# Kernel optimization log

Measured on AMD Instinct MI355X. Metric: run time of the kernel, lower is better.

Reference implementation:

```python
import math
import numpy as np
import jax
import jax.numpy as jnp
from jax import lax

D_MODEL = 1024
BATCH = 2
SEQ = 8192
DEPTH = 4

N_A_LAYERS = DEPTH // 2
N_B_LAYERS = DEPTH - N_A_LAYERS

NSA_HEADS = 16
NSA_KV_HEADS = 4
NSA_GROUP = NSA_HEADS // NSA_KV_HEADS
HEAD_DIM = 64
CMP_BLOCK = 32
CMP_STRIDE = 16
SEL_BLOCK = 64
SEL_TOP_N = 16
WINDOW = 512
PHI_HIDDEN = 256
NSA_Q_W = NSA_HEADS * HEAD_DIM
NSA_KV_W = NSA_KV_HEADS * HEAD_DIM
NSA_IN_W = NSA_Q_W + 6 * NSA_KV_W + 3 * NSA_HEADS

DIFF_HEADS = 8
DIFF_QK_DIM = 64
DIFF_V_DIM = 128
DIFF_Q_W = DIFF_HEADS * 2 * DIFF_QK_DIM
DIFF_V_W = DIFF_HEADS * DIFF_V_DIM

ROT_DIM = HEAD_DIM // 4
ROPE_THETA = 500000.0

FFN_DIM = 2752
CONV_WIDTH = 3

Q_BLOCK = 128
EPS = 1e-6
NEG = -1e30
FORCE = 1e4


def rmsnorm(x, g):
    xf = x.astype(jnp.float32)
    y = xf * lax.rsqrt(jnp.mean(xf * xf, axis=-1, keepdims=True) + EPS)
    return (y * g.astype(jnp.float32)).astype(x.dtype)


def partial_rope(x, pos):
    half = ROT_DIM // 2
    inv = ROPE_THETA ** (-jnp.arange(half, dtype=jnp.float32) / half)
    ang = pos.astype(jnp.float32)[:, None] * inv[None, :]
    cos = jnp.cos(ang)[None, :, None, :].astype(x.dtype)
    sin = jnp.sin(ang)[None, :, None, :].astype(x.dtype)
    x1 = x[..., :half]
    x2 = x[..., half:ROT_DIM]
    return jnp.concatenate([x1 * cos - x2 * sin, x2 * cos + x1 * sin, x[..., ROT_DIM:]], axis=-1)


def masked_softmax(s, mask, axis=-1):
    s = jnp.where(mask, s.astype(jnp.float32), NEG)
    p = jax.nn.softmax(s, axis=axis)
    return jnp.where(mask, p, 0.0)


def compress(kv, pe, w1, b1, w2):
    B, S, Hk, d = kv.shape
    ch = kv.reshape(B, S // CMP_STRIDE, CMP_STRIDE, Hk, d)
    blocks = jnp.concatenate([ch[:, :-1], ch[:, 1:]], axis=2)
    blocks = blocks + pe[None, None, :, None, :]
    nc = blocks.shape[1]
    flat = blocks.transpose(0, 1, 3, 2, 4).reshape(B, nc, Hk, CMP_BLOCK * d)
    hid = jax.nn.gelu(flat @ w1 + b1)
    return hid @ w2


def nsa_mixer(h, w_in, w_out, phi_pe, phi_w1, phi_b1, phi_w2):
    B, S, _ = h.shape
    Hk, G, hd = NSA_KV_HEADS, NSA_GROUP, HEAD_DIM
    proj = h @ w_in
    q = proj[..., :NSA_Q_W].reshape(B, S, NSA_HEADS, hd)
    kv6 = proj[..., NSA_Q_W:NSA_Q_W + 6 * NSA_KV_W].reshape(B, S, 6, Hk, hd)
    kc, vc, ks, vs, kw, vw = (kv6[:, :, i] for i in range(6))
    gates = jax.nn.sigmoid(proj[..., NSA_Q_W + 6 * NSA_KV_W:].astype(jnp.float32)).astype(h.dtype)
    gates = gates.reshape(B, S, NSA_HEADS, 3)

    pos = jnp.arange(S)
    qr = partial_rope(q, pos)
    ks = partial_rope(ks, pos)
    kw = partial_rope(kw, pos)

    k_cmp = compress(kc, phi_pe[0], phi_w1[0], phi_b1[0], phi_w2[0])
    v_cmp = compress(vc, phi_pe[1], phi_w1[1], phi_b1[1], phi_w2[1])
    n_cmp = S // CMP_STRIDE - 1
    n_sel = S // SEL_BLOCK
    top_n = min(SEL_TOP_N, n_sel)
    cmp_end = jnp.arange(n_cmp) * CMP_STRIDE + CMP_BLOCK - 1
    ci = np.arange(n_cmp)[:, None]
    sj = np.arange(n_sel)[None, :]
    overlap = jnp.asarray(((ci * CMP_STRIDE < (sj + 1) * SEL_BLOCK)
                           & (ci * CMP_STRIDE + CMP_BLOCK > sj * SEL_BLOCK)).astype(np.float32))

    ks_blocks = ks.reshape(B, n_sel, SEL_BLOCK, Hk, hd).transpose(0, 3, 1, 2, 4)
    vs_blocks = vs.reshape(B, n_sel, SEL_BLOCK, Hk, hd).transpose(0, 3, 1, 2, 4)
    kw_pad = jnp.pad(kw, ((0, 0), (WINDOW, 0), (0, 0), (0, 0)))
    vw_pad = jnp.pad(vw, ((0, 0), (WINDOW, 0), (0, 0), (0, 0)))
    scale = HEAD_DIM ** -0.5
    b_ix = jnp.arange(B)[:, None, None, None]
    h_ix = jnp.arange(Hk)[None, None, :, None]
    blk = jnp.arange(n_sel)

    def block_fn(i):
        qs = i * Q_BLOCK
        t = qs + jnp.arange(Q_BLOCK)
        qb = lax.dynamic_slice_in_dim(q, qs, Q_BLOCK, axis=1).reshape(B, Q_BLOCK, Hk, G, hd)
        qrb = lax.dynamic_slice_in_dim(qr, qs, Q_BLOCK, axis=1).reshape(B, Q_BLOCK, Hk, G, hd)
        gb = lax.dynamic_slice_in_dim(gates, qs, Q_BLOCK, axis=1).reshape(B, Q_BLOCK, Hk, G, 3)

        s_c = jnp.einsum('bqkgd,bckd->bqkgc', qb, k_cmp) * scale
        m_c = cmp_end[None, :] <= t[:, None]
        p_c = masked_softmax(s_c, m_c[None, :, None, None, :])
        o_c = jnp.einsum('bqkgc,bckd->bqkgd', p_c.astype(v_cmp.dtype), v_cmp)

        imp = jnp.einsum('bqkgc,cn->bqkn', p_c, overlap)
        cur = t // SEL_BLOCK
        valid = blk[None, :] <= cur[:, None]
        forced = (blk[None, :] == 0) | (blk[None, :] == cur[:, None]) | (blk[None, :] == cur[:, None] - 1)
        imp = jnp.where(valid[None, :, None, :],
                        jnp.where(forced[None, :, None, :], FORCE, imp), NEG)
        _, idx = lax.top_k(imp, top_n)

        k_sel = ks_blocks[b_ix, h_ix, idx]
        v_sel = vs_blocks[b_ix, h_ix, idx]
        s_s = jnp.einsum('bqkgd,bqknjd->bqkgnj', qrb, k_sel) * scale
        tok = idx[..., None] * SEL_BLOCK + jnp.arange(SEL_BLOCK)
        m_s = tok <= t[None, :, None, None, None]
        p_s = masked_softmax(s_s, m_s[:, :, :, None], axis=(-2, -1))
        o_s = jnp.einsum('bqkgnj,bqknjd->bqkgd', p_s.astype(v_sel.dtype), v_sel)

        kwb = lax.dynamic_slice_in_dim(kw_pad, qs, Q_BLOCK + WINDOW, axis=1)
        vwb = lax.dynamic_slice_in_dim(vw_pad, qs, Q_BLOCK + WINDOW, axis=1)
        kpos = qs - WINDOW + jnp.arange(Q_BLOCK + WINDOW)
        m_w = (kpos[None, :] <= t[:, None]) & (kpos[None, :] > t[:, None] - WINDOW) & (kpos[None, :] >= 0)
        s_w = jnp.einsum('bqkgd,bwkd->bqkgw', qrb, kwb) * scale
        p_w = masked_softmax(s_w, m_w[None, :, None, None, :])
        o_w = jnp.einsum('bqkgw,bwkd->bqkgd', p_w.astype(vwb.dtype), vwb)

        o = gb[..., 0:1] * o_c + gb[..., 1:2] * o_s + gb[..., 2:3] * o_w
        return o.reshape(B, Q_BLOCK, NSA_Q_W)

    out = lax.map(block_fn, jnp.arange(S // Q_BLOCK))
    out = out.transpose(1, 0, 2, 3).reshape(B, S, NSA_Q_W)
    return out @ w_out


def shared_kv(x, kv_norm_g, kv_w):
    B, S, _ = x.shape
    hkv = rmsnorm(x, kv_norm_g)
    kv = hkv @ kv_w
    k = kv[..., :DIFF_Q_W].reshape(B, S, DIFF_HEADS * 2, DIFF_QK_DIM)
    k = partial_rope(k, jnp.arange(S)).reshape(B, S, DIFF_HEADS, 2, DIFF_QK_DIM)
    v = kv[..., DIFF_Q_W:].reshape(B, S, DIFF_HEADS, DIFF_V_DIM)
    return k, v


def diff_mixer(h, w_q, lam_vec, subln_g, w_out, k, v, lam_init):
    B, S, _ = h.shape
    q = (h @ w_q).reshape(B, S, DIFF_HEADS * 2, DIFF_QK_DIM)
    q = partial_rope(q, jnp.arange(S)).reshape(B, S, DIFF_HEADS, 2, DIFF_QK_DIM)
    lv = lam_vec.astype(jnp.float32)
    lam = jnp.exp(jnp.sum(lv[0] * lv[1])) - jnp.exp(jnp.sum(lv[2] * lv[3])) + lam_init
    scale = DIFF_QK_DIM ** -0.5
    kpos = jnp.arange(S)

    def block_fn(i):
        qs = i * Q_BLOCK
        t = qs + jnp.arange(Q_BLOCK)
        qb = lax.dynamic_slice_in_dim(q, qs, Q_BLOCK, axis=1)
        s = jnp.einsum('bqhcd,bkhcd->bhcqk', qb, k) * scale
        mask = kpos[None, :] <= t[:, None]
        p = masked_softmax(s, mask[None, None, None])
        a = p[:, :, 0] - lam * p[:, :, 1]
        return jnp.einsum('bhqk,bkhd->bqhd', a.astype(v.dtype), v)

    o = lax.map(block_fn, jnp.arange(S // Q_BLOCK))
    o = jnp.moveaxis(o, 0, 1).reshape(B, S, DIFF_HEADS, DIFF_V_DIM)
    o = rmsnorm(o, subln_g) * (1.0 - lam_init)
    return o.reshape(B, S, DIFF_V_W) @ w_out


def conv_glu_ffn(h, w_in, conv_w, conv_b, w_out):
    S = h.shape[1]
    u = h @ w_in
    up = jnp.pad(u, ((0, 0), (CONV_WIDTH - 1, 0), (0, 0)))
    c = conv_b
    for tap in range(CONV_WIDTH):
        c = c + up[:, tap:tap + S] * conv_w[tap]
    gate = c[..., :FFN_DIM]
    val = c[..., FFN_DIM:]
    return (jax.nn.silu(gate) * val) @ w_out


def setup_inputs(seed: int = 0) -> dict:
    key = jax.random.key(seed)
    ks = jax.random.split(key, 24)
    f32 = jnp.float32

    def nrm(k, shape, fan):
        return jax.random.normal(k, shape, f32) * (fan ** -0.5)

    def gain(k, shape):
        return 1.0 + 0.02 * jax.random.normal(k, shape, f32)

    NA, NB = N_A_LAYERS, N_B_LAYERS
    return {
        "x": jax.random.normal(ks[0], (BATCH, SEQ, D_MODEL), f32),
        "attn_norm_g": gain(ks[1], (DEPTH, D_MODEL)),
        "ffn_norm_g": gain(ks[2], (DEPTH, D_MODEL)),
        "nsa_w_in": nrm(ks[3], (NA, D_MODEL, NSA_IN_W), D_MODEL),
        "nsa_w_out": nrm(ks[4], (NA, NSA_Q_W, D_MODEL), NSA_Q_W),
        "nsa_phi_pe": 0.1 * jax.random.normal(ks[5], (NA, 2, CMP_BLOCK, HEAD_DIM), f32),
        "nsa_phi_w1": nrm(ks[6], (NA, 2, CMP_BLOCK * HEAD_DIM, PHI_HIDDEN), CMP_BLOCK * HEAD_DIM),
        "nsa_phi_b1": 0.02 * jax.random.normal(ks[7], (NA, 2, PHI_HIDDEN), f32),
        "nsa_phi_w2": nrm(ks[8], (NA, 2, PHI_HIDDEN, HEAD_DIM), PHI_HIDDEN),
        "kv_norm_g": gain(ks[9], (D_MODEL,)),
        "kv_w": nrm(ks[10], (D_MODEL, DIFF_Q_W + DIFF_V_W), D_MODEL),
        "diff_w_q": nrm(ks[11], (NB, D_MODEL, DIFF_Q_W), D_MODEL),
        "diff_lambda": 0.1 * jax.random.normal(ks[12], (NB, 4, DIFF_QK_DIM), f32),
        "diff_subln_g": gain(ks[13], (NB, DIFF_V_DIM)),
        "diff_w_out": nrm(ks[14], (NB, DIFF_V_W, D_MODEL), DIFF_V_W),
# ... rest of the reference not shown
```

## Files before the change

kernel.hip:

```cpp
#include <hip/hip_runtime.h>
#include <hip/hip_cooperative_groups.h>
#include <math.h>
#include <stdint.h>
#include <stdio.h>
namespace cg = cooperative_groups;

#ifndef ONE_LAUNCH
#define ONE_LAUNCH 1
#endif

typedef unsigned short u16;
typedef __attribute__((ext_vector_type(8))) short bf16x8;
typedef __attribute__((ext_vector_type(16))) float f32x16;
typedef __bf16 bf2_t __attribute__((ext_vector_type(2)));
typedef float f2_t __attribute__((ext_vector_type(2)));
typedef unsigned v4u __attribute__((ext_vector_type(4)));
typedef unsigned v2u __attribute__((ext_vector_type(2)));
#define DI __device__ __forceinline__

#define MFMA(a, b, c) __builtin_amdgcn_mfma_f32_32x32x16_bf16((a), (b), (c), 0, 0, 0)
typedef __attribute__((ext_vector_type(4))) float f32x4;
#define MFMA16(a, b, c) __builtin_amdgcn_mfma_f32_16x16x32_bf16((a), (b), (c), 0, 0, 0)

constexpr int T_ = 16384, S_ = 8192, D_ = 1024;
constexpr int LDP = 2608;
constexpr int FF = 2752, FF2 = 5504;
constexpr float SC = 0.125f * 1.4426950408889634f;

constexpr size_t OFF_WNI = 0;
constexpr size_t OFF_WNO = OFF_WNI + 2ull * 2608 * 1024 * 2;
constexpr size_t OFF_WP1 = OFF_WNO + 2ull * 1024 * 1024 * 2;
constexpr size_t OFF_WP2 = OFF_WP1 + 4ull * 256 * 2048 * 2;
constexpr size_t OFF_WKV = OFF_WP2 + 4ull * 64 * 256 * 2;
constexpr size_t OFF_WDQ = OFF_WKV + 2048ull * 1024 * 2;
constexpr size_t OFF_WDO = OFF_WDQ + 2ull * 1024 * 1024 * 2;
constexpr size_t OFF_WFI = OFF_WDO + 2ull * 1024 * 1024 * 2;
constexpr size_t OFF_WFO = OFF_WFI + 4ull * 5504 * 1024 * 2;
constexpr size_t OFF_ROPE = OFF_WFO + 4ull * 1024 * 2752 * 2;
constexpr size_t OFF_CB = OFF_ROPE + 8192ull * 16 * 4;
constexpr size_t OFF_BAR = OFF_CB + 4096;
constexpr size_t OFF_H = OFF_BAR + 16384;
constexpr size_t OFF_SKVK = OFF_H + (size_t)T_ * 1024 * 2;
constexpr size_t OFF_SKVV = OFF_SKVK + (size_t)T_ * 1024 * 2;
constexpr size_t OFF_XB = OFF_SKVV + (size_t)T_ * 1024 * 2;
constexpr size_t OFF_SSQ = OFF_XB + (size_t)T_ * 1024 * 2;
constexpr size_t OFF_BIG = OFF_SSQ + (size_t)T_ * 8 * 4;
constexpr size_t OFF_PROJ = OFF_BIG;
constexpr size_t OFF_KSF = OFF_PROJ + (size_t)T_ * LDP * 2;
constexpr size_t OFF_KWF = OFF_KSF + (size_t)T_ * 256 * 2;
constexpr size_t OFF_VSF = OFF_KWF + (size_t)T_ * 256 * 2;
constexpr size_t OFF_VWF = OFF_VSF + (size_t)T_ * 256 * 2;
constexpr size_t OFF_HID = OFF_VWF + (size_t)T_ * 256 * 2;
constexpr size_t OFF_KCF = OFF_HID + 2ull * 4096 * 256 * 2;
constexpr size_t OFF_VCF = OFF_KCF + 2ull * 4 * 512 * 64 * 2;
constexpr size_t OFF_ACT = OFF_BIG;
constexpr size_t OFF_HALO = OFF_ACT + (size_t)T_ * 2752 * 2;
constexpr size_t OFF_Q = OFF_BIG;
constexpr size_t OFF_KVRAW = OFF_Q + (size_t)T_ * 1024 * 2;
constexpr size_t WS_NEEDED = OFF_VCF + 2ull * 4 * 512 * 64 * 2;

struct Params {
  const float* in[20];
  float* out;
  char* ws;
};

enum { OP_PREP = 0, OP_NORM, OP_NSA_IN, OP_NSA_PACK, OP_NSA_CMP2, OP_NSA_ATTN, OP_OUTPROJ, OP_FFN1, OP_CONV, OP_FFN2,
       OP_FIX, OP_KVQ_NORM, OP_KVQ_GEMM, OP_KV_PACK, OP_DIFF_ATTN, OP_DIFF_COMB, OP_DQ_GEMM, OP_FINAL };
struct Step { int op, layer, aux; };
#define FFN_STEPS(l) {OP_FFN1, l, 0}, {OP_FFN2, l, 0}
#define NSA_STEPS(l) {OP_NSA_IN, l, 0}, {OP_NSA_PACK, l, 0}, {OP_NSA_CMP2, l, 0}, {OP_NSA_ATTN, l, 0}, {OP_OUTPROJ, l, 0}
__constant__ Step g_prog[] = {
  {OP_PREP, 0, 0},
  NSA_STEPS(0), FFN_STEPS(0),
  NSA_STEPS(1), FFN_STEPS(1),
  {OP_KVQ_GEMM, 2, 0}, {OP_KV_PACK, 2, 0}, {OP_DIFF_ATTN, 2, 0}, {OP_DIFF_COMB, 2, 0}, {OP_OUTPROJ, 2, 0}, FFN_STEPS(2),
  {OP_DQ_GEMM, 3, 0}, {OP_DIFF_ATTN, 3, 0}, {OP_DIFF_COMB, 3, 0}, {OP_OUTPROJ, 3, 0}, FFN_STEPS(3),
  {OP_FINAL, 0, 0},
};
constexpr int N_STEPS = 1 + 7 + 7 + 7 + 6 + 1;

DI int get_tid() { int t = (int)__builtin_amdgcn_workitem_id_x(); asm volatile("" : "+v"(t)); return t; }
DI int get_bid() { int b = (int)__builtin_amdgcn_workgroup_id_x(); asm volatile("" : "+s"(b)); return b; }
DI v4u mk4(unsigned a, unsigned b, unsigned c, unsigned d) { v4u r = {a, b, c, d}; return r; }
DI v2u mk2(unsigned a, unsigned b) { v2u r = {a, b}; return r; }
DI unsigned pk2(float a, float b) { f2_t v = {a, b}; bf2_t r = __builtin_convertvector(v, bf2_t); return __builtin_bit_cast(unsigned, r); }
DI float bflo(unsigned u) { return __uint_as_float(u << 16); }
DI float bfhi(unsigned u) { return __uint_as_float(u & 0xffff0000u); }
DI float bf1(u16 v) { return __uint_as_float((unsigned)v << 16); }
DI u16 f2bf(float x) { return (u16)(pk2(x, 0.f) & 0xffffu); }
DI float wave_sum(float v) {
#pragma unroll
  for (int o = 32; o >= 1; o >>= 1) v += __shfl_xor(v, o);
  return v;
}
DI void unpack8(v4u a, float* f) {
  f[0] = bflo(a.x); f[1] = bfhi(a.x); f[2] = bflo(a.y); f[3] = bfhi(a.y);
  f[4] = bflo(a.z); f[5] = bfhi(a.z); f[6] = bflo(a.w); f[7] = bfhi(a.w);
}
DI v4u pack8(const float* f) { return mk4(pk2(f[0], f[1]), pk2(f[2], f[3]), pk2(f[4], f[5]), pk2(f[6], f[7])); }
DI bf16x8 pack_frag(const f32x16& x, int s) {
  v4u r = mk4(pk2(x[8 * s + 0], x[8 * s + 1]), pk2(x[8 * s + 2], x[8 * s + 3]), pk2(x[8 * s + 4], x[8 * s + 5]), pk2(x[8 * s + 6], x[8 * s + 7]));
  return __builtin_bit_cast(bf16x8, r);
}
DI size_t kfrag_chunk(int key, int c  ) { return ((size_t)(((key >> 5) * 4 + (c >> 1)) * 64 + (c & 1) * 32 + (key & 31))) * 8; }
template <int NDVT> DI size_t vfrag_index(int key, int dv) {
  int tile = key >> 6, s = (key >> 4) & 3, kk = key & 15, h = (kk >> 2) & 1, j = ((kk >> 3) << 2) | (kk & 3);
  return ((size_t)((((tile * NDVT + (dv >> 5)) * 4 + s) * 64) + h * 32 + (dv & 31))) * 8 + j;
}

struct ARow { const u16* base; int ld; DI const u16* operator()(int row, int k) const { return base + (size_t)row * ld + k; } };
struct ACmp {
  const u16* proj; int colbase;
  DI const u16* operator()(int r, int k) const {
    int hk = r & 3, i = (r >> 2) & 511, b = r >> 11; i = i > 510 ? 510 : i;
    return proj + (size_t)(b * S_ + 16 * i + (k >> 6)) * LDP + colbase + hk * 64 + (k & 63);
  }
};
struct EpiStore { static constexpr bool kTileEpi = false; u16* C; int ld; int N;
  DI void operator()(int m, int n, float a, float b, float c, float d) const { if (n < N) *(v2u*)(C + (size_t)m * ld + n) = mk2(pk2(a, b), pk2(c, d)); } };
struct EpiResid { static constexpr bool kTileEpi = false; const float* xin; float* xout;
  DI void operator()(int m, int n, float a, float b, float c, float d) const {
    float4 x = *(const float4*)(xin + (size_t)m * D_ + n); x.x += a; x.y += b; x.z += c; x.w += d; *(float4*)(xout + (size_t)m * D_ + n) = x; } };
DI float gelu_t(float x) { const float t = x * x; const float e = __builtin_amdgcn_exp2f(x * fmaf(t, -0.1029432f, -2.3022082f)); return x * __builtin_amdgcn_rcpf(1.f + e); }
struct EpiGelu { static constexpr bool kTileEpi = false; const float* bias; u16* C;
  DI void operator()(int m, int n, float a, float b, float c, float d) const {
    float4 bb = *(const float4*)(bias + n);
    *(v2u*)(C + (size_t)m * 256 + n) = mk2(pk2(gelu_t(a + bb.x), gelu_t(b + bb.y)), pk2(gelu_t(c + bb.z), gelu_t(d + bb.w))); } };
struct EpiCmpOut { static constexpr bool kTileEpi = false; u16* kcf; u16* vcf; int kv;
  DI void operator()(int m, int n, float a, float b, float c, float d) const {
    if (n >= 64) return;
    int hk = m & 3, i = (m >> 2) & 511, bb = m >> 11;
    if (i == 511) { a = b = c = d = 0.f; }
    size_t sb = (size_t)(bb * 4 + hk) * 512 * 64;
    if (kv == 0) { *(v2u*)(kcf + sb + kfrag_chunk(i, n >> 3) + (n & 7)) = mk2(pk2(a, b), pk2(c, d)); }
    else { vcf[sb + vfrag_index<2>(i, n)] = f2bf(a); vcf[sb + vfrag_index<2>(i, n + 1)] = f2bf(b); vcf[sb + vfrag_index<2>(i, n + 2)] = f2bf(c); vcf[sb + vfrag_index<2>(i, n + 3)] = f2bf(d); }
  } };


DI float rrow(const float* __restrict__ ssq, int m) {
  const float4 a = *(const float4*)(ssq + (size_t)m * 8), b = *(const float4*)(ssq + (size_t)m * 8 + 4);
  return rsqrtf(((a.x + a.y) + (a.z + a.w) + (b.x + b.y) + (b.z + b.w)) * (1.f / 1024.f) + 1e-6f);
}
constexpr int CT_ROW = 264;
struct EpiStoreT { static constexpr bool kTileEpi = true; static constexpr bool kRs = true;
  u16* C; int ld; const float* ssq;
  DI void tile(f32x4 (&acc)[8][4], const float (&rs)[4], int m0, int n0, int N, char* smem) const {
    u16* Ct = (u16*)smem;
    const int tid = get_tid(), lane = tid & 63, wave = tid >> 6, wm = wave & 1, wn = wave >> 1, l15 = lane & 15, lq = lane >> 4;
    __syncthreads();
#pragma unroll
    for (int ni = 0; ni < 8; ++ni)
#pragma unroll
      for (int mi = 0; mi < 4; ++mi) {
        const int m = wm * 64 + mi * 16 + l15, n = wn * 128 + ni * 16 + 4 * lq;
        const float s = rs[mi];
        *(v2u*)(Ct + m * CT_ROW + n) = mk2(pk2(acc[ni][mi][0] * s, acc[ni][mi][1] * s), pk2(acc[ni][mi][2] * s, acc[ni][mi][3] * s));
      }
    __syncthreads();
    const int ch = tid & 31, r0 = tid >> 5;
    if (n0 + ch * 8 < N) {
#pragma unroll
      for (int k = 0; k < 16; ++k) {
        const int m = r0 + 8 * k;
        *(v4u*)(C + (size_t)(m0 + m) * ld + n0 + ch * 8) = *(const v4u*)(Ct + m * CT_ROW + ch * 8);
      }
    }
  } };
constexpr int RT_ROW = 132;
template <bool F32IN>
struct EpiResidT { static constexpr bool kTileEpi = true; static constexpr bool kRs = false;
  const float* xin; float* xout; u16* xb; float* ssq;
  DI void tile(f32x4 (&acc)[8][4], const float (&rs)[4], int m0, int n0, int N, char* smem) const {
    float* Rt = (float*)smem;
    const int tid = get_tid(), lane = tid & 63, wave = tid >> 6, wm = wave & 1, wn = wave >> 1, l15 = lane & 15, lq = lane >> 4;
    const int ch = tid & 31, r0 = tid >> 5;
    if constexpr (!F32IN) {
      for (int pass = 0; pass < 2; ++pass) {
        v2u ur[16];
        const unsigned voff = (unsigned)(r0 * D_ + ch * 4);
        u16* const pbase = xb + (size_t)m0 * D_ + n0 + pass * 128;
#pragma unroll
        for (int k = 0; k < 16; ++k) ur[k] = *(const v2u*)(pbase + (size_t)(8 * k) * D_ + voff);
        __syncthreads();
        if (wn == pass) {
#pragma unroll
          for (int ni = 0; ni < 8; ++ni)
#pragma unroll
            for (int mi = 0; mi < 4; ++mi) {
              const int m = wm * 64 + mi * 16 + l15, n = ni * 16 + 4 * lq;
              *(float4*)(Rt + m * RT_ROW + n) = make_float4(acc[ni][mi][0], acc[ni][mi][1], acc[ni][mi][2], acc[ni][mi][3]);
            }
        }
        __syncthreads();
#pragma unroll
        for (int k = 0; k < 16; ++k) {
          if ((k & 3) == 0) __builtin_amdgcn_sched_barrier(0);
          const int m = r0 + 8 * k;
          float4 x = make_float4(bflo(ur[k].x), bfhi(ur[k].x), bflo(ur[k].y), bfhi(ur[k].y));
          const float4 a = *(const float4*)(Rt + m * RT_ROW + ch * 4);
          x.x += a.x; x.y += a.y; x.z += a.z; x.w += a.w;
          *(v2u*)(pbase + (size_t)(8 * k) * D_ + voff) = mk2(pk2(x.x, x.y), pk2(x.z, x.w));
          float ss = x.x * x.x + x.y * x.y + x.z * x.z + x.w * x.w;
#pragma unroll
          for (int o = 16; o >= 1; o >>= 1) ss += __shfl_xor(ss, o);
          if (ch == 0) ssq[(size_t)(m0 + m) * 8 + ((n0 >> 7) + pass)] = ss;
        }
      }
      return;
    }
    for (int pass = 0; pass < 2; ++pass) {
      float4 xr[8];
#pragma unroll
      for (int k = 0; k < 8; ++k) {
        const size_t o_ = (size_t)(m0 + r0 + 8 * k) * D_ + n0 + pass * 128 + ch * 4;
        if constexpr (F32IN) xr[k] = *(const float4*)(xin + o_);
        else { const v2u u_ = *(const v2u*)(xb + o_); xr[k] = make_float4(bflo(u_.x), bfhi(u_.x), bflo(u_.y), bfhi(u_.y)); }
      }
      __syncthreads();
      if (wn == pass) {
#pragma unroll
        for (int ni = 0; ni < 8; ++ni)
#pragma unroll
          for (int mi = 0; mi < 4; ++mi) {
            const int m = wm * 64 + mi * 16 + l15, n = ni * 16 + 4 * lq;
            *(float4*)(Rt + m * RT_ROW + n) = make_float4(acc[ni][mi][0], acc[ni][mi][1], acc[ni][mi][2], acc[ni][mi][3]);
          }
      }
      __syncthreads();
#pragma unroll 1
      for (int kh = 0; kh < 2; ++kh) {
        if (kh == 1) {
#pragma unroll
          for (int k = 0; k < 8; ++k) {
            const size_t o_ = (size_t)(m0 + r0 + 8 * (8 + k)) * D_ + n0 + pass * 128 + ch * 4;
            if constexpr (F32IN) xr[k] = *(const float4*)(xin + o_);
            else { const v2u u_ = *(const v2u*)(xb + o_); xr[k] = make_float4(bflo(u_.x), bfhi(u_.x), bflo(u_.y), bfhi(u_.y)); }
          }
        }
#pragma unroll
        for (int k = 0; k < 8; ++k) {
          const int m = r0 + 8 * (kh * 8 + k);
          const size_t off = (size_t)(m0 + m) * D_ + n0 + pass * 128 + ch * 4;
          float4 x = xr[k];
          const float4 a = *(const float4*)(Rt + m * RT_ROW + ch * 4);
          x.x += a.x; x.y += a.y; x.z += a.z; x.w += a.w;
          *(v2u*)(xb + off) = mk2(pk2(x.x, x.y), pk2(x.z, x.w));
          float ss = x.x * x.x + x.y * x.y + x.z * x.z + x.w * x.w;
#pragma unroll
          for (int o = 16; o >= 1; o >>= 1) ss += __shfl_xor(ss, o);
          if (ch == 0) ssq[(size_t)(m0 + m) * 8 + ((n0 >> 7) + pass)] = ss;
        }
      }
    }
  } };
constexpr int UT_ROW = 136;
DI float silu_mul(float g, float v) { return g * __builtin_amdgcn_rcpf(1.f + __expf(-g)) * v; }
struct EpiConvGlu { static constexpr bool kTileEpi = true; static constexpr bool kRs = true;
  u16* act; u16* halo; const float* cw; const float* cb; const float* ssq;
  DI void tile(f32x4 (&acc)[8][4], const float (&rs)[4], int m0, int n0, int N, char* smem) const {
    u16* Ut = (u16*)smem;
    const int tid = get_tid(), lane = tid & 63, wave = tid >> 6, wm = wave & 1, wn = wave >> 1, l15 = lane & 15, lq = lane >> 4;
    for (int pass = 0; pass < 2; ++pass) {
    if (n0 + pass * 128 >= N) break;
    const int tm = m0 >> 7, tn = (n0 >> 7) + pass;
    const int c = tid & 7, j0 = tn * 64 + c * 8;
    float wg[3][8], wv[3][8], bg[8], bv[8];
#pragma unroll
    for (int hq = 0; hq < 2; ++hq) {
#pragma unroll
      for (int tp = 0; tp < 3; ++tp) {
        float4 a = *(const float4*)(cw + tp * FF2 + j0 + 4 * hq), b = *(const float4*)(cw + tp * FF2 + FF + j0 + 4 * hq);
        wg[tp][4 * hq] = a.x; wg[tp][4 * hq + 1] = a.y; wg[tp][4 * hq + 2] = a.z; wg[tp][4 * hq + 3] = a.w;
        wv[tp][4 * hq] = b.x; wv[tp][4 * hq + 1] = b.y; wv[tp][4 * hq + 2] = b.z; wv[tp][4 * hq + 3] = b.w;
      }
      float4 a = *(const float4*)(cb + j0 + 4 * hq), b = *(const float4*)(cb + FF + j0 + 4 * hq);
      bg[4 * hq] = a.x; bg[4 * hq + 1] = a.y; bg[4 * hq + 2] = a.z; bg[4 * hq + 3] = a.w;
      bv[4 * hq] = b.x; bv[4 * hq + 1] = b.y; bv[4 * hq + 2] = b.z; bv[4 * hq + 3] = b.w;
    }
    __syncthreads();
    if (wn == pass) {
#pragma unroll
    for (int ni = 0; ni < 8; ++ni)
#pragma unroll
      for (int mi = 0; mi < 4; ++mi) {
        const int m = wm * 64 + mi * 16 + l15, n = ni * 16 + 4 * lq;
        const float s = rs[mi];
        *(v2u*)(Ut + m * UT_ROW + n) = mk2(pk2(acc[ni][mi][0] * s, acc[ni][mi][1] * s), pk2(acc[ni][mi][2] * s, acc[ni][mi][3] * s));
      }
    }
    __syncthreads();
// ... 807 lines not shown
DI unsigned xb_add(unsigned* p, unsigned v) { return __hip_atomic_fetch_add(p, v, __ATOMIC_RELAXED, __HIP_MEMORY_SCOPE_AGENT); }
DI unsigned xb_xcc_id() { return (unsigned)__builtin_amdgcn_s_getreg((3 << 11) | 20) & 0xFu; }
#define XB_SPIN(cond, bar) do { unsigned _sp = 0; while (cond) { __builtin_amdgcn_s_sleep(1); \
    if ((++_sp & 255u) == 0u) { if (xb_ld(&(bar)[XB_TMO])) break; if (_sp > XB_SPIN_CAP) { atomicAdd(&(bar)[XB_TMO], 1u); break; } } } } while (0)
struct XcdBarrier { unsigned* bar; unsigned x; volatile LAS unsigned* st; };
DI XcdBarrier xcd_barrier_post(unsigned* bar, volatile LAS unsigned* st) {
  XcdBarrier b; b.bar = bar; b.x = xb_xcc_id(); b.st = st;
  if (__builtin_amdgcn_workitem_id_x() == 0) (void)xb_add(&bar[XB_XCNT(b.x)], 1u);
  return b;
}
DI void xcd_barrier_complete(unsigned* bar, unsigned x, unsigned& nloc, unsigned& nx) {
  const unsigned G = gridDim.x * gridDim.y * gridDim.z;
  unsigned sum, cnt, mine, sp = 0u;
  for (;;) {
    sum = 0u; cnt = 0u; mine = 0u;
#pragma unroll
    for (unsigned j = 0; j < 16; ++j) { const unsigned c = xb_ld(&bar[XB_XCNT(j)]); sum += c; cnt += (c > 0u) ? 1u : 0u; mine = (j == x) ? c : mine; }
    if (sum == G) break;
    __builtin_amdgcn_s_sleep(1);
    if ((++sp & 255u) == 0u) { if (xb_ld(&bar[XB_TMO])) break; if (sp > XB_SPIN_CAP) { atomicAdd(&bar[XB_TMO], 1u); break; } }
  }
  nloc = mine > 0u ? mine : 1u; nx = cnt > 0u ? cnt : 1u;
}
DI void xcd_barrier(const XcdBarrier& b) {
  asm volatile("s_waitcnt vmcnt(0)" ::: "memory");
  __syncthreads();
  if (__builtin_amdgcn_workitem_id_x() == 0) {
    unsigned* bar = b.bar;
    __builtin_amdgcn_s_waitcnt(0);
    unsigned nloc = b.st[0], nx = b.st[1];
    if (nloc == 0u) { xcd_barrier_complete(bar, b.x, nloc, nx); b.st[0] = nloc; b.st[1] = nx; }
    const unsigned old = xb_add(&bar[XB_XSUB(b.x)], 1u);
    const unsigned gen = old / nloc;
    if (old + 1u == (gen + 1u) * nloc) {
      __builtin_amdgcn_fence(__ATOMIC_RELEASE, "agent");
      asm volatile("s_waitcnt vmcnt(0)" ::: "memory");
      const unsigned og = xb_add(&bar[XB_TOP], 1u);
      const unsigned tg = og / nx;
      if (og + 1u == (tg + 1u) * nx) xb_add(&bar[XB_TOPGEN], 1u);
      else XB_SPIN(xb_ld(&bar[XB_TOPGEN]) == tg, bar);
      __builtin_amdgcn_fence(__ATOMIC_ACQUIRE, "agent");
      xb_add(&bar[XB_XGEN(b.x)], 1u);
      asm volatile("s_waitcnt vmcnt(0)" ::: "memory");
    } else {
      XB_SPIN(xb_ld(&bar[XB_XGEN(b.x)]) == gen, bar);
      __builtin_amdgcn_fence(__ATOMIC_ACQUIRE, "agent");
      asm volatile("s_waitcnt vmcnt(0)" ::: "memory");
    }
  }
  __syncthreads();
}

DI bool xcd_tile(int bid, int round, int G, int MT, int NT, int& tm, int& tn) {
  const int mx = MT >> 3, q = (bid >> 3) + (G >> 3) * round;
  if (q >= mx * NT) return false;
  tm = (bid & 7) * mx + q % mx; tn = q / mx;
  return true;
}
DI int snake(int r, int G, int j) { return r * G + ((r & 1) ? (G - 1 - j) : j); }

DI void run_step(const Params& pk, const Step st, char* smem) {
  const int G = gridDim.x, bid = get_bid(), tid = get_tid(), lane = tid & 63, wave = tid >> 6;
  const int L = st.layer;
  size_t z = 0;
  asm volatile("" : "+s"(z));
  Params p;
#pragma unroll
  for (int i = 0; i < 20; ++i) p.in[i] = pk.in[i] + z;
  p.out = pk.out + z;
  p.ws = pk.ws + z;
  char* ws = p.ws;
  float* xcur = p.out;
  switch (st.op) {
  case OP_PREP: {
    const int n_rope = 256, n_cb = 32, n_norm = 4096;
    const int total = N_TR_TILES + n_rope + n_cb + n_norm;
    int tj = 0, tbase = 0;
    for (int w = bid; w < total; w += G) {
      if (w < N_TR_TILES) { transpose_tile(pk, z, w, smem, tj, tbase); continue; }
      int k = w - N_TR_TILES;
      if (k < n_rope) {
        int idx = k * 256 + tid; int t = idx >> 3, i = idx & 7;
        float inv = powf(500000.f, -(float)i / 8.f);
        float ang = (float)t * inv;
        float* rp = (float*)(ws + OFF_ROPE) + (size_t)t * 16;
        rp[i] = cosf(ang); rp[8 + i] = sinf(ang);
        continue;
      }
      k -= n_rope;
      if (k < n_cb) {
        int lkv = k >> 3, j0 = (k & 7) * 32;
        int jj = tid & 31, kg = tid >> 5;
        const float* pe = p.in[5] + lkv * 2048;
        const float* w1 = p.in[6] + (size_t)lkv * 2048 * 256;
        float s = 0.f;
        for (int kk = kg * 256; kk < kg * 256 + 256; ++kk) s += pe[kk] * w1[(size_t)kk * 256 + j0 + jj];
        float* part = (float*)smem;
        __syncthreads();
        part[tid] = s;
        __syncthreads();
        if (tid < 32) { float a = p.in[7][lkv * 256 + j0 + tid]; for (int q = 0; q < 8; ++q) a += part[q * 32 + tid]; ((float*)(ws + OFF_CB))[lkv * 256 + j0 + tid] = a; }
        continue;
      }
      k -= n_cb;
      { int row = k * 4 + wave; prep_row_x(p.in[0] + (size_t)row * D_, (u16*)(ws + OFF_XB) + (size_t)row * D_, (float*)(ws + OFF_SSQ) + (size_t)row * 8, lane); }
    }
  } break;
  case OP_NORM: {
    const float* g = (st.aux ? p.in[2] : p.in[1]) + L * D_;
    for (int k = bid; k < 4096; k += G) { int row = k * 4 + wave; norm_row_bf16(xcur + (size_t)row * D_, g, (u16*)(ws + OFF_H) + (size_t)row * D_, lane); }
  } break;
  case OP_FINAL: {
    const u16* xbp = (const u16*)(ws + OFF_XB);
    for (int k = bid; k < 4096; k += 2 * G) {
      const int k2 = k + G;
      const size_t ra_ = (size_t)(k * 4 + wave) * D_, rc_ = (size_t)((k2 < 4096 ? k2 : k) * 4 + wave) * D_;
      v4u ua[2], uc[2];
#pragma unroll
      for (int q = 0; q < 2; ++q) { ua[q] = ((const v4u*)(xbp + ra_))[q * 64 + lane]; uc[q] = ((const v4u*)(xbp + rc_))[q * 64 + lane]; }
      float fa[16], fc[16];
      unpack8(ua[0], fa); unpack8(ua[1], fa + 8); unpack8(uc[0], fc); unpack8(uc[1], fc + 8);
      float sa = 0.f, sc = 0.f;
#pragma unroll
      for (int e2 = 0; e2 < 16; ++e2) { sa += fa[e2] * fa[e2]; sc += fc[e2] * fc[e2]; }
      sa = wave_sum(sa); sc = wave_sum(sc);
      const float ra = rsqrtf(sa * (1.f / 1024.f) + 1e-6f), rc = rsqrtf(sc * (1.f / 1024.f) + 1e-6f);
#pragma unroll
      for (int q = 0; q < 2; ++q) {
        const int c2 = (q * 64 + lane) * 2;
        const float4 g0 = ((const float4*)p.in[19])[c2], g1 = ((const float4*)p.in[19])[c2 + 1];
        ((float4*)(xcur + ra_))[c2] = make_float4(fa[q * 8] * ra * g0.x, fa[q * 8 + 1] * ra * g0.y, fa[q * 8 + 2] * ra * g0.z, fa[q * 8 + 3] * ra * g0.w);
        ((float4*)(xcur + ra_))[c2 + 1] = make_float4(fa[q * 8 + 4] * ra * g1.x, fa[q * 8 + 5] * ra * g1.y, fa[q * 8 + 6] * ra * g1.z, fa[q * 8 + 7] * ra * g1.w);
        if (k2 < 4096) {
          ((float4*)(xcur + rc_))[c2] = make_float4(fc[q * 8] * rc * g0.x, fc[q * 8 + 1] * rc * g0.y, fc[q * 8 + 2] * rc * g0.z, fc[q * 8 + 3] * rc * g0.w);
          ((float4*)(xcur + rc_))[c2 + 1] = make_float4(fc[q * 8 + 4] * rc * g1.x, fc[q * 8 + 5] * rc * g1.y, fc[q * 8 + 6] * rc * g1.z, fc[q * 8 + 7] * rc * g1.w);
        }
      }
    }
  } break;
  case OP_NSA_IN: {
    ARow af{(const u16*)(ws + OFF_XB), D_};
    EpiStoreT ep{(u16*)(ws + OFF_PROJ), LDP, (const float*)(ws + OFF_SSQ)};
    const u16* Bt = (const u16*)(ws + OFF_WNI) + (size_t)L * LDP * 1024;
    for (int r = 0, tm, tn; xcd_tile(bid, r, G, 128, 11, tm, tn); ++r) gemm_tile(af, Bt, LDP, 1024, tm * 128, tn * 256, ep, smem);
  } break;
  case OP_NSA_PACK: {
    const u16* proj = (const u16*)(ws + OFF_PROJ);
    const float* rope = (const float*)(ws + OFF_ROPE);
    const int n_g = 64, n_k = 2 * 256, n_v = 2 * 2048;
    for (int w = bid; w < n_g + n_k + n_v; w += G) {
      if (w < n_g) {
        int kv = w >> 5, lt = w & 31;
        ACmp af{proj, 1024 + kv * 256};
        EpiGelu ep{(const float*)(ws + OFF_CB) + (L * 2 + kv) * 256, (u16*)(ws + OFF_HID) + (size_t)kv * 4096 * 256};
        gemm_tile(af, (const u16*)(ws + OFF_WP1) + (size_t)(L * 2 + kv) * 256 * 2048, 256, 2048, lt * 128, 0, ep, smem);
        continue;
      }
      int k = w - n_g;
      if (k < n_k) {
        int str = k >> 8, task = (k & 255) * 256 + tid;
        pack_k_task(proj, LDP, 1024 + (str ? 1024 : 512), 4, (u16*)(ws + (str ? OFF_KWF : OFF_KSF)), rope, task);
        continue;
      }
      k -= n_k;
      { int str = k >> 11, task = (k & 2047) * 256 + tid;
        pack_v_task<2>(proj, LDP, 1024 + (str ? 1280 : 768), 4, (u16*)(ws + (str ? OFF_VWF : OFF_VSF)), task); }
    }
  } break;
  case OP_NSA_CMP2: {
    for (int w = bid; w < 64; w += G) {
      int kv = w >> 5, lt = w & 31;
      ARow af{(const u16*)(ws + OFF_HID) + (size_t)kv * 4096 * 256, 256};
      EpiCmpOut ep{(u16*)(ws + OFF_KCF), (u16*)(ws + OFF_VCF), kv};
      gemm_tile(af, (const u16*)(ws + OFF_WP2) + (size_t)(L * 2 + kv) * 64 * 256, 64, 256, lt * 128, 0, ep, smem);
    }
  } break;
  case OP_NSA_ATTN: {
    for (int r = 0;; ++r) { int it = snake(r, G, bid); if (r * G >= 2048) break; if (it < 2048) nsa_attn_item(p, it, smem); }
  } break;
  case OP_OUTPROJ: {
    ARow af{(const u16*)(ws + OFF_H), D_};
    const u16* Bt = L < 2 ? (const u16*)(ws + OFF_WNO) + (size_t)L * 1024 * 1024 : (const u16*)(ws + OFF_WDO) + (size_t)(L - 2) * 1024 * 1024;
    {
      EpiResidT<false> ep{nullptr, nullptr, (u16*)(ws + OFF_XB), (float*)(ws + OFF_SSQ)};
      for (int r = 0, tm, tn; xcd_tile(bid, r, G, 128, 4, tm, tn); ++r) gemm_tile(af, Bt, 1024, 1024, tm * 128, tn * 256, ep, smem);
    }
  } break;
  case OP_FFN1: {
    ARow af{(const u16*)(ws + OFF_XB), D_};
    EpiConvGlu ep{(u16*)(ws + OFF_ACT), (u16*)(ws + OFF_HALO), p.in[16] + (size_t)L * 3 * FF2, p.in[17] + (size_t)L * FF2, (const float*)(ws + OFF_SSQ)};
    const u16* Bt = (const u16*)(ws + OFF_WFI) + (size_t)L * FF2 * 1024;
    for (int r = 0, tm, tn; xcd_tile(bid, r, G, 128, 22, tm, tn); ++r) gemm_tile(af, Bt, FF2, 1024, tm * 128, tn * 256, ep, smem);
  } break;
  case OP_FIX: {
    for (int k = bid; k < 344; k += G)
      ffn_fix_task((const u16*)(ws + OFF_HALO), (u16*)(ws + OFF_ACT), p.in[16] + (size_t)L * 3 * FF2, p.in[17] + (size_t)L * FF2, k * 256 + tid);
  } break;
  case OP_FFN2: {
    ARow af{(const u16*)(ws + OFF_ACT), FF};
    EpiResidT<false> ep{nullptr, nullptr, (u16*)(ws + OFF_XB), (float*)(ws + OFF_SSQ)};
    const u16* Bt = (const u16*)(ws + OFF_WFO) + (size_t)L * 1024 * FF;
    for (int r = 0, tm, tn; xcd_tile(bid, r, G, 128, 4, tm, tn); ++r) {
      for (int q = tid; q < 688; q += 256)
        ffn_fix_task((const u16*)(ws + OFF_HALO), (u16*)(ws + OFF_ACT), p.in[16] + (size_t)L * 3 * FF2, p.in[17] + (size_t)L * FF2, (tm * 2 + q / 344) * 344 + q % 344);
      gemm_tile(af, Bt, 1024, FF, tm * 128, tn * 256, ep, smem);
    }
  } break;
  case OP_KVQ_GEMM: {
    for (int r = 0, tm, tn; xcd_tile(bid, r, G, 128, 12, tm, tn); ++r) {
      if (tn < 8) {
        ARow af{(const u16*)(ws + OFF_XB), D_}; EpiStoreT ep{(u16*)(ws + OFF_KVRAW), 2048, (const float*)(ws + OFF_SSQ)};
        gemm_tile(af, (const u16*)(ws + OFF_WKV), 2048, 1024, tm * 128, tn * 256, ep, smem);
      } else {
        ARow af{(const u16*)(ws + OFF_XB), D_}; EpiStoreT ep{(u16*)(ws + OFF_Q), D_, (const float*)(ws + OFF_SSQ)};
        gemm_tile(af, (const u16*)(ws + OFF_WDQ), 1024, 1024, tm * 128, (tn - 8) * 256, ep, smem);
      }
    }
  } break;
  case OP_DQ_GEMM: {
    ARow af{(const u16*)(ws + OFF_XB), D_}; EpiStoreT ep{(u16*)(ws + OFF_Q), D_, (const float*)(ws + OFF_SSQ)};
    for (int r = 0, tm, tn; xcd_tile(bid, r, G, 128, 4, tm, tn); ++r) gemm_tile(af, (const u16*)(ws + OFF_WDQ) + 1024 * 1024, 1024, 1024, tm * 128, tn * 256, ep, smem);
  } break;
  case OP_KV_PACK: {
    const u16* kvr = (const u16*)(ws + OFF_KVRAW);
    const float* rope = (const float*)(ws + OFF_ROPE);
    const int n_k = 1024, n_v = 8192;
    for (int w = bid; w < n_k + n_v; w += G) {
      if (w < n_k) pack_k16_task(kvr, 2048, 0, 16, (u16*)(ws + OFF_SKVK), rope, w * 256 + tid);
      else pack_v16_task(kvr, 2048, 1024, 8, (u16*)(ws + OFF_SKVV), (w - n_k) * 256 + tid);
    }
  } break;
  case OP_DIFF_ATTN: {
    for (int r = 0;; ++r) { int it = snake(r, G, bid); if (r * G >= 2048) break; if (it < 2048) diff_attn_item(p, it, smem); }
  } break;
  case OP_DIFF_COMB: {
    for (int k = bid; k < 4096; k += G) diff_comb_row(p, L - 2, L, k * 4 + wave, lane);
  } break;
  }
}

__global__ void __launch_bounds__(256, 2) mega(Params p, int s_lo, int s_hi) {
  __shared__ __attribute__((aligned(16))) char smem[73728];
  __shared__ uint4 xb_words;
  cg::grid_group grid = cg::this_grid();
  const bool multi = (s_hi - s_lo) > 1;
  XcdBarrier xb;
  if (multi) {
    if (__builtin_amdgcn_workitem_id_x() == 0) xb_words = make_uint4(0u, 0u, 0u, 0u);
    __syncthreads();
    xb = xcd_barrier_post((unsigned*)(p.ws + OFF_BAR), (volatile LAS unsigned*)&xb_words);
  }
  for (int s = s_lo; s < s_hi; ++s) {
    Step st = g_prog[s];
    run_step(p, st, smem);
    if (s + 1 < s_hi) { if (s_hi > 4096) grid.sync();   xcd_barrier(xb); }
  }
}

extern "C" void kernel_launch(void* const* d_in, const int* in_sizes, int n_in, void* d_out, int out_size, void* d_ws, size_t ws_size,
                              hipStream_t stream) {
  (void)in_sizes; (void)n_in; (void)out_size;
  static int grid_blocks = 0;
  if (!grid_blocks) {
    int dev = 0, cus = 0, per_cu = 0;
    hipGetDevice(&dev);
    hipDeviceGetAttribute(&cus, hipDeviceAttributeMultiprocessorCount, dev);
    hipOccupancyMaxActiveBlocksPerMultiprocessor(&per_cu, mega, 256, 0);
    if (per_cu < 1) per_cu = 1;
    if (per_cu > 2) per_cu = 2;
    grid_blocks = cus * per_cu;
  }
  if (ws_size < WS_NEEDED) { fprintf(stderr, "workspace too small: %zu < %zu\n", ws_size, (size_t)WS_NEEDED); return; }
  Params p{};
  for (int i = 0; i < 20; ++i) p.in[i] = (const float*)d_in[i];
  p.out = (float*)d_out;
  p.ws = (char*)d_ws;
#if ONE_LAUNCH
  hipMemsetAsync((char*)d_ws + OFF_BAR, 0, XCD_BAR_WORDS * 4, stream);
  int lo = 0, hi = N_STEPS;
  void* args[] = {&p, &lo, &hi};
  hipError_t e = hipLaunchCooperativeKernel((void*)mega, dim3(grid_blocks), dim3(256), args, 0, stream);
  if (e != hipSuccess) fprintf(stderr, "cooperative launch failed: %s (grid %d)\n", hipGetErrorString(e), grid_blocks);
#else
  for (int s = 0; s < N_STEPS; ++s) mega<<<grid_blocks, 256, 0, stream>>>(p, s, s + 1);
#endif
}
```

Before: 5.013 ms.

## Fuse NSA compression second GEMM into first GEMM tile epilogue, dropping CMP2 step

The compression MLP's second layer (hidden 256 -> 64) now runs inside the epilogue of the first GEMM tile. The GELU hidden tile is staged in shared memory and multiplied by W2 with 16x16 MFMAs, then written straight into the K/V compressed fragment buffers. This removes the separate OP_NSA_CMP2 step, its grid-wide barrier and the round trip of the hidden activations through global memory. In exchange, the 64 compression tiles carry a longer epilogue inside the pack step, and W2 is read from global memory on every k-step.

```diff
diff --git a/kernel.hip b/kernel.hip
--- a/kernel.hip
+++ b/kernel.hip
@@ -69,7 +69,7 @@
        OP_FIX, OP_KVQ_NORM, OP_KVQ_GEMM, OP_KV_PACK, OP_DIFF_ATTN, OP_DIFF_COMB, OP_DQ_GEMM, OP_FINAL };
 struct Step { int op, layer, aux; };
 #define FFN_STEPS(l) {OP_FFN1, l, 0}, {OP_FFN2, l, 0}
-#define NSA_STEPS(l) {OP_NSA_IN, l, 0}, {OP_NSA_PACK, l, 0}, {OP_NSA_CMP2, l, 0}, {OP_NSA_ATTN, l, 0}, {OP_OUTPROJ, l, 0}
+#define NSA_STEPS(l) {OP_NSA_IN, l, 0}, {OP_NSA_PACK, l, 0}, {OP_NSA_ATTN, l, 0}, {OP_OUTPROJ, l, 0}
 __constant__ Step g_prog[] = {
   {OP_PREP, 0, 0},
   NSA_STEPS(0), FFN_STEPS(0),
@@ -78,7 +78,7 @@
   {OP_DQ_GEMM, 3, 0}, {OP_DIFF_ATTN, 3, 0}, {OP_DIFF_COMB, 3, 0}, {OP_OUTPROJ, 3, 0}, FFN_STEPS(3),
   {OP_FINAL, 0, 0},
 };
-constexpr int N_STEPS = 1 + 7 + 7 + 7 + 6 + 1;
+constexpr int N_STEPS = 1 + 6 + 6 + 7 + 6 + 1;
 
 DI int get_tid() { int t = (int)__builtin_amdgcn_workitem_id_x(); asm volatile("" : "+v"(t)); return t; }
 DI int get_bid() { int b = (int)__builtin_amdgcn_workgroup_id_x(); asm volatile("" : "+s"(b)); return b; }
@@ -137,6 +137,50 @@
     else { vcf[sb + vfrag_index<2>(i, n)] = f2bf(a); vcf[sb + vfrag_index<2>(i, n + 1)] = f2bf(b); vcf[sb + vfrag_index<2>(i, n + 2)] = f2bf(c); vcf[sb + vfrag_index<2>(i, n + 3)] = f2bf(d); }
   } };
 
+
+struct EpiCmpFused { static constexpr bool kTileEpi = true; static constexpr bool kRs = false;
+  const float* bias; const u16* W2T; u16* kcf; u16* vcf; int kv;
+  DI void tile(f32x4 (&acc)[8][4], const float (&rs)[4], int m0, int n0, int N, char* smem) const {
+    u16* Ht = (u16*)smem;
+    const int tid = get_tid(), lane = tid & 63, wave = tid >> 6, wm = wave & 1, wn = wave >> 1, l15 = lane & 15, lq = lane >> 4;
+    __syncthreads();
+#pragma unroll
+    for (int ni = 0; ni < 8; ++ni) {
+      const int n = wn * 128 + ni * 16 + 4 * lq;
+      const float4 bb = *(const float4*)(bias + n);
+#pragma unroll
+      for (int mi = 0; mi < 4; ++mi) {
+        const int m = wm * 64 + mi * 16 + l15;
+        *(v2u*)(Ht + m * 264 + n) = mk2(pk2(gelu_t(acc[ni][mi][0] + bb.x), gelu_t(acc[ni][mi][1] + bb.y)), pk2(gelu_t(acc[ni][mi][2] + bb.z), gelu_t(acc[ni][mi][3] + bb.w)));
+      }
+    }
+    __syncthreads();
+    f32x4 a2[4][2];
+#pragma unroll
+    for (int nj = 0; nj < 4; ++nj)
+#pragma unroll
+      for (int mi = 0; mi < 2; ++mi)
+#pragma unroll
+        for (int i = 0; i < 4; ++i) a2[nj][mi][i] = 0.f;
+#pragma unroll
+    for (int ks = 0; ks < 8; ++ks) {
+      bf16x8 fb[2], fa[4];
+#pragma unroll
+      for (int mi = 0; mi < 2; ++mi) fb[mi] = *(const bf16x8*)(Ht + (wave * 32 + mi * 16 + l15) * 264 + ks * 32 + lq * 8);
+#pragma unroll
+      for (int nj = 0; nj < 4; ++nj) fa[nj] = *(const bf16x8*)(W2T + (nj * 16 + l15) * 256 + ks * 32 + lq * 8);
+#pragma unroll
+      for (int nj = 0; nj < 4; ++nj)
+#pragma unroll
+        for (int mi = 0; mi < 2; ++mi) a2[nj][mi] = MFMA16(fa[nj], fb[mi], a2[nj][mi]);
+    }
+    EpiCmpOut out{kcf, vcf, kv};
+#pragma unroll
+    for (int nj = 0; nj < 4; ++nj)
+#pragma unroll
+      for (int mi = 0; mi < 2; ++mi)
+        out(m0 + wave * 32 + mi * 16 + l15, nj * 16 + 4 * lq, a2[nj][mi][0], a2[nj][mi][1], a2[nj][mi][2], a2[nj][mi][3]);
+  } };
 
 DI float rrow(const float* __restrict__ ssq, int m) {
   const float4 a = *(const float4*)(ssq + (size_t)m * 8), b = *(const float4*)(ssq + (size_t)m * 8 + 4);
@@ -1250,7 +1294,7 @@
       if (w < n_g) {
         int kv = w >> 5, lt = w & 31;
         ACmp af{proj, 1024 + kv * 256};
-        EpiGelu ep{(const float*)(ws + OFF_CB) + (L * 2 + kv) * 256, (u16*)(ws + OFF_HID) + (size_t)kv * 4096 * 256};
+        EpiCmpFused ep{(const float*)(ws + OFF_CB) + (L * 2 + kv) * 256, (const u16*)(ws + OFF_WP2) + (size_t)(L * 2 + kv) * 64 * 256, (u16*)(ws + OFF_KCF), (u16*)(ws + OFF_VCF), kv};
         gemm_tile(af, (const u16*)(ws + OFF_WP1) + (size_t)(L * 2 + kv) * 256 * 2048, 256, 2048, lt * 128, 0, ep, smem);
         continue;
       }
```

After: 5.008 ms. Within noise of the previous version (-0.1%).
